# Kernel optimization log

Hardware: AMD Instinct MI355X
Metric: run time of the kernel (lower is better)

Reference implementation:

```python
"""Hybrid parallel-branch decoder layer (Griffin-style gated merge) with a causal
Conformer convolution branch and a causal LongNet-style dilated sliding-window
attention branch, both widened Mamba-style with a SiLU gate path, under adaLN
conditioning.

Inputs:
  x          (BATCH, SEQ, D_MODEL) float32   residual stream
  c          (BATCH, D_MODEL)      float32   per-sequence conditioning vector
  positions  (BATCH, SEQ)          int32     absolute token positions (rotary)
  per-layer parameters stacked over a leading DEPTH axis, plus final norm gain
Output:
  (BATCH, SEQ, D_MODEL)
"""
import jax, jax.numpy as jnp
from jax import lax
import numpy as np

D_MODEL = 1024
BATCH = 4
SEQ = 8192
DEPTH = 1

CONV_WIDTH = 1024
CONV_SIZE = 31
HEAD_DIM = 64
HEADS_PER_GROUP = 8
DILATION_GROUPS = ((128, 1), (512, 4), (2048, 16))
N_GROUPS = len(DILATION_GROUPS)
N_ATT_HEADS = N_GROUPS * HEADS_PER_GROUP
ATT_QKV = N_ATT_HEADS * HEAD_DIM
ATT_OUT = HEADS_PER_GROUP * HEAD_DIM
ROT_DIM = HEAD_DIM // 4
ROPE_THETA = 500000.0
BLOCK = 128
MAX_POS_OFFSET = 4096
EPS = 1e-6
NEG_INF = -1e30

IN_SPLITS = (CONV_WIDTH, CONV_WIDTH, CONV_WIDTH,
             ATT_QKV, ATT_QKV, ATT_QKV, ATT_OUT,
             D_MODEL, D_MODEL)
IN_COLS = sum(IN_SPLITS)


def _rmsnorm(x, g):
    xf = x.astype(jnp.float32)
    y = xf * lax.rsqrt(jnp.mean(xf * xf, axis=-1, keepdims=True) + EPS)
    return (y * g.astype(jnp.float32)).astype(x.dtype)


def _layernorm(x, g, b):
    xf = x.astype(jnp.float32)
    mu = jnp.mean(xf, axis=-1, keepdims=True)
    var = jnp.mean(jnp.square(xf - mu), axis=-1, keepdims=True)
    y = (xf - mu) * lax.rsqrt(var + EPS)
    return (y * g.astype(jnp.float32) + b.astype(jnp.float32)).astype(x.dtype)


def _partial_rope(t, positions):
    half = ROT_DIM // 2
    inv_freq = ROPE_THETA ** (-(jnp.arange(half, dtype=jnp.float32) * 2.0 / ROT_DIM))
    ang = positions.astype(jnp.float32)[..., None] * inv_freq
    cos = jnp.cos(ang)[:, :, None, :]
    sin = jnp.sin(ang)[:, :, None, :]
    tf = t.astype(jnp.float32)
    t1, t2 = tf[..., :half], tf[..., half:ROT_DIM]
    out = jnp.concatenate([t1 * cos - t2 * sin, t2 * cos + t1 * sin, tf[..., ROT_DIM:]], axis=-1)
    return out.astype(t.dtype)


def _dilated_window_group(q, k, v, window, dilation):
    """Causal dilated window attention: query t attends keys t, t-d, ..., t-window.
    q, k, v: (B, S, H, E). Keys are gathered by stride: the sequence is split into
    `dilation` residue subsequences, on which the pattern is a banded window of
    window//dilation steps, evaluated over 128-query blocks with one previous block.
    Returns normalised output (B,S,H,E), row max (B,S,H), softmax denominator (B,S,H)."""
    b, s, h, e = q.shape
    L = s // dilation
    w_sub = window // dilation
    nb = -(-L // BLOCK)
    lp = nb * BLOCK

    def to_sub(t):
        return t.reshape(b, L, dilation, h, e).transpose(0, 2, 3, 1, 4)

    qs, ks, vs = to_sub(q), to_sub(k), to_sub(v)
    qs = jnp.pad(qs, ((0, 0), (0, 0), (0, 0), (0, lp - L), (0, 0)))
    ks = jnp.pad(ks, ((0, 0), (0, 0), (0, 0), (BLOCK, lp - L), (0, 0)))
    vs = jnp.pad(vs, ((0, 0), (0, 0), (0, 0), (BLOCK, lp - L), (0, 0)))
    qb = qs.reshape(b, dilation, h, nb, BLOCK, e)

    def band(t):
        prev = t[:, :, :, :lp].reshape(b, dilation, h, nb, BLOCK, e)
        cur = t[:, :, :, BLOCK:].reshape(b, dilation, h, nb, BLOCK, e)
        return jnp.concatenate([prev, cur], axis=-2)

    kb, vb = band(ks), band(vs)
    scores = jnp.einsum('bdhnqe,bdhnke->bdhnqk', qb.astype(jnp.float32),
                        kb.astype(jnp.float32)) * (e ** -0.5)
    qi = jnp.arange(BLOCK)[:, None]
    kj = jnp.arange(2 * BLOCK)[None, :]
    dist = qi + BLOCK - kj
    key_idx = jnp.arange(nb)[:, None, None] * BLOCK - BLOCK + kj[None]
    mask = (dist >= 0) & (dist <= w_sub) & (key_idx >= 0)
    scores = jnp.where(mask, scores, NEG_INF)
    m = jnp.max(scores, axis=-1)
    p = jnp.exp(scores - m[..., None])
    den = jnp.sum(p, axis=-1)
    o = jnp.einsum('bdhnqk,bdhnke->bdhnqe', p, vb.astype(jnp.float32)) / den[..., None]

    def from_sub(t):
        tail = t.shape[5:]
        t = t.reshape((b, dilation, h, lp) + tail)[:, :, :, :L]
        t = jnp.moveaxis(t, 3, 1)
        return t.reshape((b, s, h) + tail)

    return from_sub(o), from_sub(m), from_sub(den)


def setup_inputs(seed: int = 0) -> dict:
    key = jax.random.key(seed)
    ks = jax.random.split(key, 16)
    f32 = jnp.float32
    x = jax.random.normal(ks[0], (BATCH, SEQ, D_MODEL), f32)
    c = jax.random.normal(ks[1], (BATCH, D_MODEL), f32)
    positions = (jnp.arange(SEQ, dtype=jnp.int32)[None, :]
                 + jax.random.randint(ks[2], (BATCH, 1), 0, MAX_POS_OFFSET, dtype=jnp.int32))
    norm_g = 1.0 + 0.05 * jax.random.normal(ks[3], (DEPTH, D_MODEL), f32)
    w_ada = 0.5 * D_MODEL ** -0.5 * jax.random.normal(ks[4], (DEPTH, D_MODEL, 3 * D_MODEL), f32)
    b_ada = 0.02 * jax.random.normal(ks[5], (DEPTH, 3 * D_MODEL), f32)
    w_in = D_MODEL ** -0.5 * jax.random.normal(ks[6], (DEPTH, D_MODEL, IN_COLS), f32)
    conv_w = CONV_SIZE ** -0.5 * jax.random.normal(ks[7], (DEPTH, CONV_SIZE, CONV_WIDTH), f32)
    conv_b = 0.02 * jax.random.normal(ks[8], (DEPTH, CONV_WIDTH), f32)
    conv_ln_g = 1.0 + 0.05 * jax.random.normal(ks[9], (DEPTH, CONV_WIDTH), f32)
    conv_ln_b = 0.02 * jax.random.normal(ks[10], (DEPTH, CONV_WIDTH), f32)
    w_conv_out = CONV_WIDTH ** -0.5 * jax.random.normal(ks[11], (DEPTH, CONV_WIDTH, D_MODEL), f32)
    w_att_out = ATT_OUT ** -0.5 * jax.random.normal(ks[12], (DEPTH, ATT_OUT, D_MODEL), f32)
    w_o = D_MODEL ** -0.5 * jax.random.normal(ks[13], (DEPTH, D_MODEL, D_MODEL), f32)
    final_g = 1.0 + 0.05 * jax.random.normal(ks[14], (D_MODEL,), f32)
    return {"x": x, "c": c, "positions": positions, "norm_g": norm_g,
            "w_ada": w_ada, "b_ada": b_ada, "w_in": w_in, "conv_w": conv_w,
            "conv_b": conv_b, "conv_ln_g": conv_ln_g, "conv_ln_b": conv_ln_b,
            "w_conv_out": w_conv_out, "w_att_out": w_att_out, "w_o": w_o,
            "final_g": final_g}


def reference(x, c, positions, norm_g, w_ada, b_ada, w_in, conv_w, conv_b, conv_ln_g,
              conv_ln_b, w_conv_out, w_att_out, w_o, final_g):
    b, s, _ = x.shape
    split_idx = np.cumsum(IN_SPLITS)[:-1].tolist()
    for layer in range(DEPTH):
        mod = c @ w_ada[layer] + b_ada[layer]
        shift, scale, gate = [t[:, None, :] for t in jnp.split(mod, 3, axis=-1)]
        h = _rmsnorm(x, norm_g[layer]) * (1.0 + scale) + shift

        proj = h @ w_in[layer]
        (glu_a, glu_b, z_conv, q, k, v, z_att, g_conv, g_att) = jnp.split(proj, split_idx, axis=-1)

        u = glu_a * jax.nn.sigmoid(glu_b)
        u = lax.conv_general_dilated(
            u, conv_w[layer][:, None, :].astype(u.dtype), window_strides=(1,),
            padding=[(CONV_SIZE - 1, 0)], dimension_numbers=('NWC', 'WIO', 'NWC'),
            feature_group_count=CONV_WIDTH) + conv_b[layer]
        u = jax.nn.silu(_layernorm(u, conv_ln_g[layer], conv_ln_b[layer]))
        y_conv = (u * jax.nn.silu(z_conv)) @ w_conv_out[layer]

        q = _partial_rope(q.reshape(b, s, N_ATT_HEADS, HEAD_DIM), positions)
        k = _partial_rope(k.reshape(b, s, N_ATT_HEADS, HEAD_DIM), positions)
        v = v.reshape(b, s, N_ATT_HEADS, HEAD_DIM)
        outs, maxes, dens = [], [], []
        for gi, (window, dilation) in enumerate(DILATION_GROUPS):
            sl = slice(gi * HEADS_PER_GROUP, (gi + 1) * HEADS_PER_GROUP)
            o_g, m_g, d_g = _dilated_window_group(q[:, :, sl], k[:, :, sl], v[:, :, sl],
                                                  window, dilation)
            outs.append(o_g); maxes.append(m_g); dens.append(d_g)
        m_all = jnp.maximum(jnp.maximum(maxes[0], maxes[1]), maxes[2])
        wts = [d_g * jnp.exp(m_g - m_all) for m_g, d_g in zip(maxes, dens)]
        w_sum = wts[0] + wts[1] + wts[2]
        att = (wts[0][..., None] * outs[0] + wts[1][..., None] * outs[1]
               + wts[2][..., None] * outs[2]) / w_sum[..., None]
        att = att.reshape(b, s, ATT_OUT).astype(x.dtype)
        y_att = (att * jax.nn.silu(z_att)) @ w_att_out[layer]

        merged = jax.nn.sigmoid(g_conv) * y_conv + jax.nn.sigmoid(g_att) * y_att
        x = x + gate * (merged @ w_o[layer])
    return _rmsnorm(x, final_g)
```

## Files before the change

### kernel.hip

```cpp
#include <hip/hip_runtime.h>
#include <hip/hip_cooperative_groups.h>
#include <cstdio>
#include <cstdint>
namespace cg = cooperative_groups;
#define LAS __attribute__((address_space(3)))
namespace pg8 {
#define PG8_LAS __attribute__((address_space(3)))
typedef unsigned short bf16_t;
typedef short bf16x8 __attribute__((ext_vector_type(8)));
typedef float f32x4 __attribute__((ext_vector_type(4)));
typedef unsigned u32x4 __attribute__((ext_vector_type(4)));
constexpr int BM = 256, BK = 64, HALF = 128, HTB = HALF * BK * 2  , STAGE_BYTES = 8 * HTB, NXCD = 8, WGM = 8;

__host__ __device__ __forceinline__ int lds_byte(int r, int c) { const int st = (r >> 4) * 2 + (c >> 5), rr = r & 15, cc = c & 31, ob = rr * 64 + cc * 2; return st * 1024 + (ob ^ (((ob >> 9) & 1) << 5)); }
__host__ __device__ __forceinline__ void stage_rc(int b, int& R, int& C) { const int st = b / 1024, sb = b % 1024, swz = sb ^ (((sb >> 9) & 1) << 5); R = (st >> 1) * 16 + swz / 64; C = (st & 1) * 32 + (swz % 64) / 2; }
__host__ __device__ __forceinline__ int perm32(int rho) { const int n = rho >> 4, i = rho & 15; return 8 * (i >> 2) + 4 * n + (i & 3); }

struct Unit { int pm, pn; };
struct Gemm { const bf16_t* A; const bf16_t* Bt; int M, N, K; };

struct StaticOrder {
    int nM, nN, nwg, G, c;
    __host__ __device__ void init(int M, int N, int G_, int c_) { nM = M / BM; nN = N / BM; nwg = nM * nN; G = G_; c = c_; }
    __host__ __device__ bool next(int i, Unit& u) const {
        const long L = (long)i * G + c; if (L >= nwg) return false;
        int wgid = (int)L; { const int q = nwg / NXCD, r = nwg % NXCD, xcd = wgid % NXCD, off = wgid / NXCD; wgid = (xcd < r ? xcd * (q + 1) : r * (q + 1) + (xcd - r) * q) + off; }
        const int nig = WGM * nN, gid = wgid / nig, fm = gid * WGM, gsz = (nM - fm) < WGM ? (nM - fm) : WGM;
        u.pm = fm + ((wgid % nig) % gsz); u.pn = (wgid % nig) / gsz; return true;
    }
    __device__ __forceinline__ void a_ready(const Unit&) const {}
    __device__ __forceinline__ void done(const Unit&) const {}
};

__device__ __forceinline__ unsigned cvt_pk_bf16(float lo, float hi) { unsigned r; asm volatile("v_cvt_pk_bf16_f32 %0, %1, %2" : "=v"(r) : "v"(lo), "v"(hi)); return r; }
typedef float f32x2 __attribute__((ext_vector_type(2)));
template <class Epi, class Sched, bool ALIGN_EPI = false, bool SP2 = false>
__device__ __forceinline__ void gemm_phase(PG8_LAS unsigned char* lds, const Gemm g, const Sched& S, const Epi& E) {
    int tid_ = threadIdx.x; asm volatile("" : "+v"(tid_));
    const int tid = tid_, wid = __builtin_amdgcn_readfirstlane(tid >> 6), lane = tid & 63, wr = wid >> 2, wc = wid & 3, fr = lane & 15, fq = lane >> 4;
    const int K = g.K, nt = K / BK;
    unsigned voffA[2], voffB[2];
#pragma unroll
    for (int i = 0; i < 2; ++i) { int R, C; stage_rc(tid * 16 + i * 8192, R, C); const int Rb = Epi::PERM ? ((R & ~31) + perm32(R & 31)) : R;
        voffA[i] = (unsigned)(R * K + C) * 2u; voffB[i] = (unsigned)(Rb * K + C) * 2u; }
    const size_t kstep = (size_t)(BK * 2);
    const size_t hstep = (size_t)HALF * K * 2;
    const size_t tstep = 2 * hstep;
    const unsigned ldsw = (unsigned)wid * 1024u;
    const int aoff = lds_byte(wr * 64 + fr, fq * 8), boff = lds_byte(wc * 32 + fr, fq * 8);
#define PG8_SA(b, h) (((b) * 2 + (h)) * HTB)
#define PG8_SB(b, h) ((4 + (b) * 2 + (h)) * HTB)
#define PG8_STAGE(bufoff, gbase, voff) do { _Pragma("unroll") for (int _i = 0; _i < 2; ++_i) \
        __builtin_amdgcn_global_load_lds((const unsigned*)((const char*)(gbase) + (voff)[_i]), (PG8_LAS unsigned*)(lds + (bufoff) + ldsw + _i * 8192), 16, 0, 0); } while (0)
#define PG8_LDA(dst, b, h) do { _Pragma("unroll") for (int m = 0; m < 4; ++m) _Pragma("unroll") for (int k = 0; k < 2; ++k) dst[m][k] = *(const PG8_LAS bf16x8*)(lds + PG8_SA(b, h) + aoff + m * 2048 + k * 1024); } while (0)
#define PG8_LDB(dst, b, h) do { _Pragma("unroll") for (int n = 0; n < 2; ++n) _Pragma("unroll") for (int k = 0; k < 2; ++k) dst[n][k] = *(const PG8_LAS bf16x8*)(lds + PG8_SB(b, h) + boff + n * 2048 + k * 1024); } while (0)
#define PG8_MMA(ai, bj, At, Bt) do { __builtin_amdgcn_s_setprio(1); _Pragma("unroll") for (int m = 0; m < 4; ++m) _Pragma("unroll") for (int n = 0; n < 2; ++n) _Pragma("unroll") for (int k = 0; k < 2; ++k) \
        acc[ai][bj][m][n] = __builtin_amdgcn_mfma_f32_16x16x32_bf16(Bt[n][k], At[m][k], acc[ai][bj][m][n], 0, 0, 0); __builtin_amdgcn_s_setprio(0); } while (0)
#define PG8_WAIT_V(n) asm volatile("s_waitcnt vmcnt(" #n ")" ::: "memory")
#define PG8_WAIT_L(n) asm volatile("s_waitcnt lgkmcnt(" #n ")" ::: "memory")
#define PG8_BAR __builtin_amdgcn_s_barrier()
#define PG8_SCHED __builtin_amdgcn_sched_barrier(0)
    Unit cur, nxt; int ui = 0;
    if (!S.next(0, cur)) return;
    f32x4 acc[2][2][4][2];
#pragma unroll
    for (int a = 0; a < 2; ++a)
#pragma unroll
        for (int b = 0; b < 2; ++b)
#pragma unroll
            for (int m = 0; m < 4; ++m)
#pragma unroll
                for (int n = 0; n < 2; ++n) acc[a][b][m][n] = (f32x4){0.f, 0.f, 0.f, 0.f};
    bf16x8 At[4][2], B0[2][2], B1[2][2];
    const char* cA = (const char*)g.A + (size_t)cur.pm * tstep; const char* cB = (const char*)g.Bt + (size_t)cur.pn * tstep;
    S.a_ready(cur);
    if constexpr (SP2) {
        PG8_STAGE(PG8_SB(0, 0), cB, voffB); PG8_STAGE(PG8_SB(0, 1), cB + hstep, voffB); PG8_STAGE(PG8_SA(0, 0), cA, voffA); PG8_STAGE(PG8_SA(0, 1), cA + hstep, voffA);
        if (wr == 1) PG8_BAR;
        PG8_WAIT_V(2); PG8_BAR;
        PG8_STAGE(PG8_SB(1, 0), cB + kstep, voffB); PG8_STAGE(PG8_SA(1, 0), cA + kstep, voffA); PG8_STAGE(PG8_SB(1, 1), cB + hstep + kstep, voffB);
        PG8_WAIT_V(6); PG8_BAR;
    } else {
        PG8_STAGE(PG8_SB(0, 0), cB, voffB); PG8_STAGE(PG8_SA(0, 0), cA, voffA); PG8_STAGE(PG8_SB(0, 1), cB + hstep, voffB); PG8_STAGE(PG8_SA(0, 1), cA + hstep, voffA);
        if (wr == 1) PG8_BAR;
        PG8_WAIT_V(4); PG8_BAR;
        PG8_STAGE(PG8_SB(1, 0), cB + kstep, voffB); PG8_STAGE(PG8_SA(1, 0), cA + kstep, voffA); PG8_STAGE(PG8_SB(1, 1), cB + hstep + kstep, voffB);
        PG8_WAIT_V(6); PG8_BAR;
    }
    for (;;) {
        const bool has_next = S.next(ui + 1, nxt);
        const char* nA = has_next ? (const char*)g.A + (size_t)nxt.pm * tstep : cA; const char* nB = has_next ? (const char*)g.Bt + (size_t)nxt.pn * tstep : cB;
        for (int t = 0; t < nt; t += 2) {
            const bool last = (t == nt - 2);
            const char* a1 = cA + (size_t)(t + 1) * kstep;
            const char* a2 = last ? nA : cA + (size_t)(t + 2) * kstep; const char* b2 = last ? nB : cB + (size_t)(t + 2) * kstep;
            const char* a3 = a2 + kstep; const char* b3 = b2 + kstep;
            if (last && has_next) S.a_ready(nxt);
            if constexpr (SP2) {
            PG8_LDB(B0, 0, 0); PG8_LDB(B1, 0, 1); PG8_SCHED; PG8_LDA(At, 0, 0); PG8_STAGE(PG8_SA(1, 1), a1 + hstep, voffA);
            PG8_WAIT_V(8); PG8_WAIT_L(0); PG8_BAR; PG8_MMA(0, 0, At, B0); PG8_MMA(0, 1, At, B1); PG8_BAR; PG8_SCHED;
            PG8_LDA(At, 0, 1); PG8_STAGE(PG8_SB(0, 0), b2, voffB); PG8_STAGE(PG8_SB(0, 1), b2 + hstep, voffB); PG8_STAGE(PG8_SA(0, 0), a2, voffA);
            PG8_WAIT_V(8); PG8_WAIT_L(0); PG8_BAR; PG8_MMA(1, 0, At, B0); PG8_MMA(1, 1, At, B1); PG8_BAR; PG8_SCHED;
            PG8_LDB(B0, 1, 0); PG8_LDB(B1, 1, 1); PG8_SCHED; PG8_LDA(At, 1, 0); PG8_STAGE(PG8_SA(0, 1), a2 + hstep, voffA);
            PG8_WAIT_V(8); PG8_WAIT_L(0); PG8_BAR; PG8_MMA(0, 0, At, B0); PG8_MMA(0, 1, At, B1); PG8_BAR; PG8_SCHED;
            PG8_LDA(At, 1, 1); PG8_STAGE(PG8_SB(1, 0), b3, voffB); PG8_STAGE(PG8_SB(1, 1), b3 + hstep, voffB); PG8_STAGE(PG8_SA(1, 0), a3, voffA);
            PG8_WAIT_V(8); PG8_WAIT_L(0); PG8_BAR; PG8_MMA(1, 0, At, B0); PG8_MMA(1, 1, At, B1); PG8_BAR; PG8_SCHED;
            } else {
            PG8_LDB(B0, 0, 0); PG8_SCHED; PG8_LDA(At, 0, 0); PG8_STAGE(PG8_SA(1, 1), a1 + hstep, voffA);
            PG8_WAIT_L(8); PG8_BAR; PG8_WAIT_L(0); PG8_MMA(0, 0, At, B0); PG8_BAR; PG8_SCHED;
            PG8_LDB(B1, 0, 1); PG8_STAGE(PG8_SB(0, 0), b2, voffB);
            PG8_BAR; PG8_WAIT_L(0); PG8_MMA(0, 1, At, B1); PG8_BAR;
            PG8_LDA(At, 0, 1); PG8_STAGE(PG8_SA(0, 0), a2, voffA);
            PG8_BAR; PG8_WAIT_L(0); PG8_MMA(1, 0, At, B0); PG8_BAR; PG8_SCHED;
            PG8_STAGE(PG8_SB(0, 1), b2 + hstep, voffB);
            PG8_WAIT_V(6); PG8_BAR; PG8_MMA(1, 1, At, B1); PG8_BAR;
            PG8_LDB(B0, 1, 0); PG8_SCHED; PG8_LDA(At, 1, 0); PG8_STAGE(PG8_SA(0, 1), a2 + hstep, voffA);
            PG8_WAIT_L(8); PG8_BAR; PG8_WAIT_L(0); PG8_MMA(0, 0, At, B0); PG8_BAR; PG8_SCHED;
            PG8_LDB(B1, 1, 1); PG8_STAGE(PG8_SB(1, 0), b3, voffB);
            PG8_BAR; PG8_WAIT_L(0); PG8_MMA(0, 1, At, B1); PG8_BAR;
            PG8_LDA(At, 1, 1); PG8_STAGE(PG8_SA(1, 0), a3, voffA);
            PG8_BAR; PG8_WAIT_L(0); PG8_MMA(1, 0, At, B0); PG8_BAR; PG8_SCHED;
            PG8_STAGE(PG8_SB(1, 1), b3 + hstep, voffB);
            PG8_WAIT_V(6); PG8_BAR; PG8_MMA(1, 1, At, B1); PG8_BAR;
            }
        }
        if constexpr (ALIGN_EPI) { if (wr == 0) PG8_BAR; }
        if constexpr (!Epi::AFTER_DRAIN) { E(acc, cur, wr, wc, fr, fq); S.done(cur); }
        if (!has_next) break;
#pragma unroll
        for (int a = 0; a < 2; ++a)
#pragma unroll
            for (int b = 0; b < 2; ++b)
#pragma unroll
                for (int m = 0; m < 4; ++m)
#pragma unroll
                    for (int n = 0; n < 2; ++n) acc[a][b][m][n] = (f32x4){0.f, 0.f, 0.f, 0.f};
        cur = nxt; cA = nA; cB = nB; ++ui;
        if constexpr (ALIGN_EPI) { if (wr == 1) PG8_BAR; }
    }
    PG8_WAIT_V(0);
    if constexpr (!ALIGN_EPI) { if (wr == 0) PG8_BAR; }
    PG8_BAR;
    if constexpr (Epi::AFTER_DRAIN) { E.fused(acc, cur, wr, wc, fr, fq, lds, wid, lane); S.done(cur); }
#undef PG8_SA
#undef PG8_SB
#undef PG8_STAGE
#undef PG8_LDA
#undef PG8_LDB
#undef PG8_MMA
#undef PG8_WAIT_V
#undef PG8_WAIT_L
#undef PG8_BAR
#undef PG8_SCHED
}
}
#define XB_TMO      128
#define XB_XCNT(j)  (256  + 64 * (j))
#define XB_XSUB(j)  (1280 + 64 * (j))
#define XB_XGEN(j)  (2304 + 64 * (j))
#define XB_TOP      3328
#define XB_TOPGEN   3392
#define XCD_BAR_WORDS 3456
#define XB_SPIN_CAP (1u << 18)

__device__ __forceinline__ unsigned xb_ld(unsigned* p)              { return __hip_atomic_load(p, __ATOMIC_RELAXED, __HIP_MEMORY_SCOPE_AGENT); }
__device__ __forceinline__ unsigned xb_add(unsigned* p, unsigned v) { return __hip_atomic_fetch_add(p, v, __ATOMIC_RELAXED, __HIP_MEMORY_SCOPE_AGENT); }
__device__ __forceinline__ unsigned xb_xcc_id() { return (unsigned)__builtin_amdgcn_s_getreg((3 << 11) | 20) & 0xFu; }
#define XB_SPIN(cond, bar) do { unsigned _sp = 0; while (cond) { __builtin_amdgcn_s_sleep(1); \
    if ((++_sp & 255u) == 0u) { if (xb_ld(&(bar)[XB_TMO])) break; if (_sp > XB_SPIN_CAP) { atomicAdd(&(bar)[XB_TMO], 1u); break; } } } } while (0)
// ... 31 lines not shown
        unsigned nloc = b.st[0], nx = b.st[1];
        if (nloc == 0u) { xcd_barrier_complete(bar, b.x, nloc, nx); b.st[0] = nloc; b.st[1] = nx; }
        const unsigned old = xb_add(&bar[XB_XSUB(b.x)], 1u);
        const unsigned gen = old / nloc;
        if (old + 1u == (gen + 1u) * nloc) {
            __builtin_amdgcn_fence(__ATOMIC_RELEASE, "agent");
            asm volatile("s_waitcnt vmcnt(0)" ::: "memory");
            const unsigned og = xb_add(&bar[XB_TOP], 1u);
            const unsigned tg = og / nx;
            if (og + 1u == (tg + 1u) * nx) xb_add(&bar[XB_TOPGEN], 1u);
            else XB_SPIN(xb_ld(&bar[XB_TOPGEN]) == tg, bar);
            __builtin_amdgcn_fence(__ATOMIC_ACQUIRE, "agent");
            xb_add(&bar[XB_XGEN(b.x)], 1u);
            asm volatile("s_waitcnt vmcnt(0)" ::: "memory");
        } else {
            XB_SPIN(xb_ld(&bar[XB_XGEN(b.x)]) == gen, bar);
            __builtin_amdgcn_fence(__ATOMIC_ACQUIRE, "agent");
            asm volatile("s_waitcnt vmcnt(0)" ::: "memory");
        }
    }
    __syncthreads();
}

typedef unsigned short bf16_t;
typedef short bf16x8 __attribute__((ext_vector_type(8)));
typedef short s16x4 __attribute__((ext_vector_type(4)));
typedef float f32x4 __attribute__((ext_vector_type(4)));
typedef unsigned u32x4 __attribute__((ext_vector_type(4)));
typedef unsigned u32x2 __attribute__((ext_vector_type(2)));
typedef float f32x2 __attribute__((ext_vector_type(2)));

constexpr int NB = 4, SEQ = 8192, DM = 1024, M = NB * SEQ, NIN = 10240, QP = 1536;
constexpr size_t MiB = 1u << 20;
constexpr size_t WS_BAR = 512 * 1024  , WS_MOD = 0, WS_CS = 1 * MiB, WS_SSQ = 3 * MiB, WS_LSE = 5 * MiB, WS_W1T = 8 * MiB, WS_WCO = 28 * MiB, WS_WAO = 30 * MiB, WS_WO = 31 * MiB,
                 WS_U = 36 * MiB, WS_ZC = 100 * MiB, WS_Q = 164 * MiB, WS_K = 260 * MiB, WS_V = 356 * MiB, WS_GA = 452 * MiB, WS_END = 484 * MiB;
constexpr size_t WS_MG = WS_U, WS_T = WS_K, WS_A2 = WS_V;
constexpr size_t DO_H = 0, DO_ZA = 64 * MiB, DO_GC = 96 * MiB;
constexpr int LDS_BYTES = 147456;
constexpr int REP_P0 = 1, REP_P1 = 1, REP_P3 = 1, REP_P4 = 1, REP_P5 = 1, REP_CONV = 1, REP_ATT = 1;
constexpr float QSCALE = 0.125f * 1.4426950408889634f;
constexpr float EPS = 1e-6f;

struct Params {
    const float *x, *c; const int* pos; const float *norm_g, *w_ada, *b_ada, *w_in, *conv_w, *conv_b, *ln_g, *ln_b, *w_co, *w_ao, *w_o, *final_g;
    float* out; unsigned char* ws;
    float f0, f1, f2, f3, f4, f5, f6, f7;
};

__device__ __forceinline__ unsigned pk2(float lo, float hi) { return pg8::cvt_pk_bf16(lo, hi); }
__device__ __forceinline__ float bflo(unsigned w) { return __uint_as_float(w << 16); }
__device__ __forceinline__ float bfhi(unsigned w) { return __uint_as_float(w & 0xffff0000u); }
__device__ __forceinline__ float sigm(float x) { return __builtin_amdgcn_rcpf(1.f + __expf(-x)); }
__device__ __forceinline__ float wave_sum(float v) {
#pragma unroll
    for (int o = 1; o < 64; o <<= 1) v += __shfl_xor(v, o);
    return v;
}
__device__ __forceinline__ u32x4 pack8(const f32x4 a, const f32x4 b) { u32x4 w; w.x = pk2(a[0], a[1]); w.y = pk2(a[2], a[3]); w.z = pk2(b[0], b[1]); w.w = pk2(b[2], b[3]); return w; }
__device__ __forceinline__ f32x4 sigm4(const f32x4 v) { return (f32x4){sigm(v[0]), sigm(v[1]), sigm(v[2]), sigm(v[3])}; }
__device__ __forceinline__ unsigned un8x4(const f32x4 s) {
    const unsigned a = (unsigned)(s[0] * 255.f + 0.5f), b = (unsigned)(s[1] * 255.f + 0.5f), c = (unsigned)(s[2] * 255.f + 0.5f), d = (unsigned)(s[3] * 255.f + 0.5f);
    return a | (b << 8) | (c << 16) | (d << 24);
}
__device__ __forceinline__ f32x4 deq8(unsigned w) { return (f32x4){(float)(w & 255u), (float)((w >> 8) & 255u), (float)((w >> 16) & 255u), (float)(w >> 24)} * (1.0f / 255.0f); }
__device__ __forceinline__ f32x4 bf4lo(unsigned w0, unsigned w1) { return (f32x4){bflo(w0), bfhi(w0), bflo(w1), bfhi(w1)}; }

__device__ __forceinline__ size_t qkv_off(int b, int g, int j, int t) { const int sh = 2 * g; return ((size_t)(((b * 3 + g) * 8 + j) * SEQ + ((t & ((1 << sh) - 1)) << (13 - sh)) + (t >> sh))) * 64; }

struct Epi1 {
    static constexpr bool PERM = true, AFTER_DRAIN = false;
    unsigned char *ws, *dout;
    __device__ __forceinline__ void operator()(const f32x4 (&acc)[2][2][4][2], const pg8::Unit& u, int wr, int wc, int fr, int fq) const {
        const int pn = u.pn, row0 = u.pm * 256 + wr * 64 + fr, cl = wc * 32 + 8 * fq;
        bf16_t* const U = (bf16_t*)(ws + WS_U); bf16_t* const ZC = (bf16_t*)(ws + WS_ZC); bf16_t* const Q = (bf16_t*)(ws + WS_Q); bf16_t* const K = (bf16_t*)(ws + WS_K); bf16_t* const V = (bf16_t*)(ws + WS_V);
        bf16_t* const ZA = (bf16_t*)(dout + DO_ZA); unsigned char* const GC8 = dout + DO_GC; unsigned char* const GA8 = ws + WS_GA; const float* const CS = (const float*)(ws + WS_CS);
        if (pn < 8) {
#pragma unroll
            for (int ai = 0; ai < 2; ++ai)
#pragma unroll
                for (int m = 0; m < 4; ++m) {
                    const size_t row = (size_t)(row0 + ai * 128 + m * 16);
                    const f32x4 a0 = acc[ai][0][m][0] * sigm4(acc[ai][1][m][0]), a1 = acc[ai][0][m][1] * sigm4(acc[ai][1][m][1]);
                    *(u32x4*)(U + row * 1024 + pn * 128 + cl) = pack8(a0, a1);
                }
        } else if (pn < 12 || pn == 30 || pn == 31) {
            bf16_t* base = pn < 12 ? ZC : ZA; const int pitch = pn < 12 ? 1024 : 512, col0 = (pn < 12 ? (pn - 8) : (pn - 30)) * 256 + cl;
#pragma unroll
            for (int ai = 0; ai < 2; ++ai)
#pragma unroll
                for (int m = 0; m < 4; ++m) {
                    const size_t row = (size_t)(row0 + ai * 128 + m * 16);
#pragma unroll
                    for (int bj = 0; bj < 2; ++bj) {
                        const f32x4 v0 = acc[ai][bj][m][0], v1 = acc[ai][bj][m][1];
                        *(u32x4*)(base + row * pitch + col0 + bj * 128) = pack8(v0 * sigm4(v0), v1 * sigm4(v1));
                    }
                }
        } else if (pn < 24) {
            const bool isq = pn < 18; bf16_t* base = isq ? Q : K; const int pl = pn - (isq ? 12 : 18), g = pl >> 1, dim0 = (wc & 1) * 32 + 8 * fq; const float sc = isq ? QSCALE : 1.0f;
            const bool rot = ((wc & 1) == 0) && (fq < 2);
#pragma unroll
            for (int ai = 0; ai < 2; ++ai)
#pragma unroll
// ... 1 lines not shown
                    const size_t row = (size_t)(row0 + ai * 128 + m * 16);
                    f32x4 cv = (f32x4){1.f, 1.f, 1.f, 1.f}, sv = (f32x4){0.f, 0.f, 0.f, 0.f};
                    if (rot) { cv = *(const f32x4*)(CS + row * 16 + 4 * fq); sv = *(const f32x4*)(CS + row * 16 + 8 + 4 * fq); }
#pragma unroll
                    for (int bj = 0; bj < 2; ++bj) {
                        const f32x4 v0 = acc[ai][bj][m][0], v1 = acc[ai][bj][m][1];
                        const f32x4 n0 = (v0 * cv - v1 * sv) * sc, n1 = (v1 * cv + v0 * sv) * sc;
                        *(u32x4*)(base + qkv_off((int)(row >> 13), g, (4 * pl + 2 * bj + (wc >> 1)) & 7, (int)(row & (SEQ - 1))) + dim0) = pack8(n0, n1);
                    }
                }
        } else if (pn < 30) {
            const int pl = pn - 24, g = pl >> 1, dim0 = (wc & 1) * 32 + 8 * fq;
#pragma unroll
            for (int ai = 0; ai < 2; ++ai)
#pragma unroll
                for (int m = 0; m < 4; ++m) {
                    const size_t row = (size_t)(row0 + ai * 128 + m * 16);
#pragma unroll
                    for (int bj = 0; bj < 2; ++bj) *(u32x4*)(V + qkv_off((int)(row >> 13), g, (4 * pl + 2 * bj + (wc >> 1)) & 7, (int)(row & (SEQ - 1))) + dim0) = pack8(acc[ai][bj][m][0], acc[ai][bj][m][1]);
                }
        } else {
            unsigned char* base = pn < 36 ? GC8 : GA8; const int col0 = (pn - (pn < 36 ? 32 : 36)) * 256 + cl;
#pragma unroll
            for (int ai = 0; ai < 2; ++ai)
#pragma unroll
                for (int m = 0; m < 4; ++m) {
                    const size_t row = (size_t)(row0 + ai * 128 + m * 16);
#pragma unroll
                    for (int bj = 0; bj < 2; ++bj) { u32x2 w; w.x = un8x4(sigm4(acc[ai][bj][m][0])); w.y = un8x4(sigm4(acc[ai][bj][m][1])); *(u32x2*)(base + row * 1024 + col0 + bj * 128) = w; }
                }
        }
    }
};
struct Epi3 {
    static constexpr bool PERM = true, AFTER_DRAIN = false;
    const unsigned char* GC8; bf16_t* T;
    __device__ __forceinline__ void operator()(const f32x4 (&acc)[2][2][4][2], const pg8::Unit& u, int wr, int wc, int fr, int fq) const {
        const int row0 = u.pm * 256 + wr * 64 + fr, col0 = u.pn * 256 + wc * 32 + 8 * fq;
#pragma unroll
        for (int ai = 0; ai < 2; ++ai)
#pragma unroll
            for (int m = 0; m < 4; ++m) {
                const size_t row = (size_t)(row0 + ai * 128 + m * 16);
#pragma unroll
                for (int bj = 0; bj < 2; ++bj) {
                    const u32x2 g = *(const u32x2*)(GC8 + row * 1024 + col0 + bj * 128);
                    *(u32x4*)(T + row * 1024 + col0 + bj * 128) = pack8(acc[ai][bj][m][0] * deq8(g.x), acc[ai][bj][m][1] * deq8(g.y));
                }
            }
    }
};
struct Epi4 {
    static constexpr bool PERM = true, AFTER_DRAIN = false;
    const unsigned char* GA8; const bf16_t* T; bf16_t* MG;
    __device__ __forceinline__ void operator()(const f32x4 (&acc)[2][2][4][2], const pg8::Unit& u, int wr, int wc, int fr, int fq) const {
        const int row0 = u.pm * 256 + wr * 64 + fr, col0 = u.pn * 256 + wc * 32 + 8 * fq;
#pragma unroll
        for (int ai = 0; ai < 2; ++ai)
#pragma unroll
            for (int m = 0; m < 4; ++m) {
                const size_t row = (size_t)(row0 + ai * 128 + m * 16);
#pragma unroll
                for (int bj = 0; bj < 2; ++bj) {
                    const u32x2 g = *(const u32x2*)(GA8 + row * 1024 + col0 + bj * 128);
                    const u32x4 t = *(const u32x4*)(T + row * 1024 + col0 + bj * 128);
                    *(u32x4*)(MG + row * 1024 + col0 + bj * 128) = pack8(bf4lo(t.x, t.y) + acc[ai][bj][m][0] * deq8(g.x), bf4lo(t.z, t.w) + acc[ai][bj][m][1] * deq8(g.y));
                }
            }
    }
};
struct Epi5 {
    static constexpr bool PERM = true, AFTER_DRAIN = false;
    const float* x; const float* MOD; float* out; const float* fg; float* xbuf; unsigned* cnt; LAS unsigned char* xl;
    __device__ __forceinline__ void operator()(const f32x4 (&acc_)[2][2][4][2], const pg8::Unit& u, int wr, int wc, int fr, int fq) const {
        f32x4 (&acc)[2][2][4][2] = const_cast<f32x4 (&)[2][2][4][2]>(acc_);
        const int row0 = u.pm * 256 + wr * 64 + fr, col0 = u.pn * 256 + wc * 32 + 8 * fq, b = u.pm >> 5, wid = wr * 4 + wc, tid = wid * 64 + fq * 16 + fr;
        LAS float* P = (LAS float*)xl; LAS float* S = (LAS float*)(xl + 4096);
        {
            f32x4 gt[2][2];
#pragma unroll
            for (int bj = 0; bj < 2; ++bj) { gt[bj][0] = *(const f32x4*)(MOD + b * 3072 + 2048 + col0 + bj * 128); gt[bj][1] = *(const f32x4*)(MOD + b * 3072 + 2048 + col0 + bj * 128 + 4); }
#pragma unroll
            for (int ai = 0; ai < 2; ++ai)
#pragma unroll
                for (int m = 0; m < 4; ++m) {
                    const size_t row = (size_t)(row0 + ai * 128 + m * 16);
                    float ss = 0.f;
#pragma unroll
                    for (int bj = 0; bj < 2; ++bj) {
                        const f32x4 xa = *(const f32x4*)(x + row * 1024 + col0 + bj * 128), xb = *(const f32x4*)(x + row * 1024 + col0 + bj * 128 + 4);
                        const f32x4 o0 = xa + gt[bj][0] * acc[ai][bj][m][0], o1 = xb + gt[bj][1] * acc[ai][bj][m][1];
                        acc[ai][bj][m][0] = o0; acc[ai][bj][m][1] = o1;
                        ss += (o0[0] * o0[0] + o0[1] * o0[1]) + (o0[2] * o0[2] + o0[3] * o0[3]) + (o1[0] * o1[0] + o1[1] * o1[1]) + (o1[2] * o1[2] + o1[3] * o1[3]);
                    }
                    ss += __shfl_xor(ss, 16); ss += __shfl_xor(ss, 32);
                    if (fq == 0) P[(ai * 128 + wr * 64 + m * 16 + fr) * 4 + wc] = ss;
                }
        }
        asm volatile("s_waitcnt lgkmcnt(0)" ::: "memory"); __builtin_amdgcn_s_barrier(); asm volatile("" ::: "memory");
        if (tid < 256) {
            const float t = (P[tid * 4 + 0] + P[tid * 4 + 1]) + (P[tid * 4 + 2] + P[tid * 4 + 3]);
            __hip_atomic_store(xbuf + ((size_t)(u.pm * 256 + tid) * 4 + u.pn), t, __ATOMIC_RELAXED, __HIP_MEMORY_SCOPE_AGENT);
        }
        asm volatile("s_waitcnt vmcnt(0)" ::: "memory");
        if (wid < 4 && fq == 0 && fr == 0) __hip_atomic_fetch_add(cnt + 64 * u.pm, 1u, __ATOMIC_RELAXED, __HIP_MEMORY_SCOPE_AGENT);
// ... 214 lines not shown
    unsigned* const pcnt = (unsigned*)(ws + WS_BAR + 65536);
    volatile LAS unsigned* const misc = (volatile LAS unsigned*)(lds + 131072 + 1024);
    if (tid == 0) { misc[0] = 0u; misc[1] = 0u; }
    __syncthreads();
    XcdBarrier xbar = xcd_barrier_post(barw, misc);
    if (G == 0x7fffffff) grid.sync();
#define GSYNC() do { xcd_barrier(xbar); RELANE(); } while (0)

    for (int it = bid; it < 96 * 8; it += G) {
        const int cgp = it % 96, kc = it / 96, n0 = cgp * 32, col = tid & 31, ks = tid >> 5;
        float a0 = 0.f, a1 = 0.f, a2 = 0.f, a3 = 0.f;
        const int kb = kc * 128 + ks * 8;
        const float* wp = p.w_ada + (size_t)kb * 3072 + n0 + col; const float* cc = p.c + kb;
#pragma unroll
        for (int k = 0; k < 8; ++k) { const float wv = wp[(size_t)k * 3072]; a0 += cc[k] * wv; a1 += cc[1024 + k] * wv; a2 += cc[2048 + k] * wv; a3 += cc[3072 + k] * wv; }
        LAS float* red = (LAS float*)lds;
        red[(ks * 4 + 0) * 32 + col] = a0; red[(ks * 4 + 1) * 32 + col] = a1; red[(ks * 4 + 2) * 32 + col] = a2; red[(ks * 4 + 3) * 32 + col] = a3;
        __syncthreads();
        if (tid < 128) { const int bb = tid >> 5; float sum = kc == 0 ? p.b_ada[n0 + col] : 0.f;
#pragma unroll
            for (int k2 = 0; k2 < 16; ++k2) sum += red[(k2 * 4 + bb) * 32 + col];
            atomicAdd(MOD + bb * 3072 + n0 + col, sum); }
        __syncthreads();
    }
    GSYNC();

    {
        LAS float* scr = (LAS float*)(lds + wave * 16384);
        constexpr int I1 = 16 * 320, I2 = 16 * 32, I3 = 8 * 32, I4 = 16 * 32;
        for (int it = gw; it < I1 + I2 + I3 + I4; it += NGW) {
            int r = it;
            if (r < I1) { transpose_item<true>(p.w_in, 1024, NIN, W1T, scr, r, lane); continue; } r -= I1;
            if (r < I2) { transpose_item<false>(p.w_co, 1024, 1024, WCO, scr, r, lane); continue; } r -= I2;
            if (r < I3) { transpose_item<false>(p.w_ao, 512, 1024, WAO, scr, r, lane); continue; } r -= I3;
            transpose_item<false>(p.w_o, 1024, 1024, WO, scr, r, lane);
        }
    }
    for (int e = bid * 512 + tid; e < M * 8; e += G * 512) {
        const int row = e >> 3, i = e & 7;
        const float fi = i == 0 ? p.f0 : i == 1 ? p.f1 : i == 2 ? p.f2 : i == 3 ? p.f3 : i == 4 ? p.f4 : i == 5 ? p.f5 : i == 6 ? p.f6 : p.f7;
        const float ang = (float)p.pos[row] * fi;
        const double rev = (double)ang * 0.15915494309189535; const float frac = (float)(rev - __builtin_rint(rev));
        CS[row * 16 + i] = __builtin_amdgcn_cosf(frac); CS[row * 16 + 8 + i] = __builtin_amdgcn_sinf(frac);
    }
    for (int row = gw; row < M; row += NGW) {
        const f32x4* xr = (const f32x4*)(p.x + (size_t)row * 1024) + lane; f32x4 v[4]; float ss = 0.f;
#pragma unroll
        for (int jx = 0; jx < 4; ++jx) { v[jx] = xr[64 * jx]; ss += (v[jx][0] * v[jx][0] + v[jx][1] * v[jx][1]) + (v[jx][2] * v[jx][2] + v[jx][3] * v[jx][3]); }
        const float rstd = 1.0f / sqrtf(wave_sum(ss) * (1.f / 1024.f) + EPS);
        const float* mb = MOD + (row >> 13) * 3072;
#pragma unroll
        for (int jx = 0; jx < 4; ++jx) { const int col = 4 * lane + 256 * jx;
            const f32x4 gg = *(const f32x4*)(p.norm_g + col), scl = *(const f32x4*)(mb + 1024 + col), sft = *(const f32x4*)(mb + col);
            const f32x4 y = v[jx] * rstd * gg * (scl + 1.0f) + sft;
            u32x2 o; o.x = pk2(y[0], y[1]); o.y = pk2(y[2], y[3]); *(u32x2*)(H + (size_t)row * 1024 + col) = o; }
    }
    GSYNC();

    for (int rep = 0; rep < REP_P1; ++rep) {
        pg8::Gemm g{H, W1T, M, NIN, 1024}; pg8::StaticOrder S; S.init(M, NIN, G, bid);
        Epi1 E{ws, dout};
        pg8::gemm_phase<Epi1, pg8::StaticOrder, true, true>(lds, g, S, E);
    }
    GSYNC();

    for (int it = bid; it < 1024 * REP_CONV; it += G) conv_item(p, lds, it & 1023, tid, it < 1024 * (REP_CONV - 1));
    if (bid < 6144) {
        AttnPre R; attn_prefetch(p, bid, tid, lane, wave, R);
        for (int idx = bid; idx < 6144; idx += G) {
            __syncthreads();
            attn_stage(lds, tid, R); const bf16x8 qf0 = R.q0, qf1 = R.q1;
            __syncthreads();
            if (idx + G < 6144) attn_prefetch(p, idx + G, tid, lane, wave, R);
            for (int rep = 0; rep < REP_ATT; ++rep) attn_compute(p, lds, idx, lane, wave, qf0, qf1);
        }
    }
    GSYNC();

    for (int rep = 0; rep < REP_P3; ++rep) {
        const bf16_t* OG = (const bf16_t*)(ws + WS_Q); const float* LSE = (const float*)(ws + WS_LSE); bf16_t* A2 = (bf16_t*)(ws + WS_A2);
        for (int e = bid * 512 + tid; e < M * 64; e += G * 512) {
            const size_t row = (size_t)(e >> 6); const int jc = e & 63, j = jc >> 3;
            const float l0 = LSE[row * 8 + j], l1 = LSE[((size_t)M + row) * 8 + j], l2 = LSE[((size_t)2 * M + row) * 8 + j];
            const float mxl = fmaxf(l0, fmaxf(l1, l2));
            float w0 = __builtin_amdgcn_exp2f(l0 - mxl), w1 = __builtin_amdgcn_exp2f(l1 - mxl), w2 = __builtin_amdgcn_exp2f(l2 - mxl);
            const float inv = 1.0f / (w0 + w1 + w2); w0 *= inv; w1 *= inv; w2 *= inv;
            const int bb = (int)(row >> 13), tt = (int)(row & (SEQ - 1)), c8 = (jc & 7) * 8;
            const u32x4 o0 = *(const u32x4*)(OG + qkv_off(bb, 0, j, tt) + c8), o1 = *(const u32x4*)(OG + qkv_off(bb, 1, j, tt) + c8), o2 = *(const u32x4*)(OG + qkv_off(bb, 2, j, tt) + c8);
            const u32x4 za = *(const u32x4*)(ZA + row * 512 + jc * 8);
            u32x4 o;
#pragma unroll
            for (int q = 0; q < 4; ++q) {
                const float lo = (w0 * bflo(o0[q]) + w1 * bflo(o1[q]) + w2 * bflo(o2[q])) * bflo(za[q]);
                const float hi = (w0 * bfhi(o0[q]) + w1 * bfhi(o1[q]) + w2 * bfhi(o2[q])) * bfhi(za[q]);
                o[q] = pk2(lo, hi);
            }
            *(u32x4*)(A2 + row * 512 + jc * 8) = o;
        }
        pg8::Gemm g{(const bf16_t*)(ws + WS_ZC), WCO, M, 1024, 1024}; pg8::StaticOrder S; S.init(M, 1024, G, bid);
        Epi3 E{GC8, (bf16_t*)(ws + WS_T)};
        pg8::gemm_phase<Epi3, pg8::StaticOrder, true, true>(lds, g, S, E);
    }
    GSYNC();

    for (int rep = 0; rep < REP_P4; ++rep) {
        pg8::Gemm g{(const bf16_t*)(ws + WS_A2), WAO, M, 1024, 512}; pg8::StaticOrder S; S.init(M, 1024, G, bid);
        Epi4 E{ws + WS_GA, (const bf16_t*)(ws + WS_T), (bf16_t*)(ws + WS_MG)};
        pg8::gemm_phase<Epi4, pg8::StaticOrder, true, true>(lds, g, S, E);
    }
    GSYNC();

    for (int rep = 0; rep < REP_P5; ++rep) {
        pg8::Gemm g{(const bf16_t*)(ws + WS_MG), WO, M, 1024, 1024}; pg8::StaticOrder S; S.init(M, 1024, G, bid);
        Epi5 E{p.x, MOD, p.out, p.final_g, SSQ, pcnt, lds + 131072 + 2048};
        pg8::gemm_phase<Epi5, pg8::StaticOrder, true, true>(lds, g, S, E);
    }
}

extern "C" void kernel_launch(void* const* d_in, const int* in_sizes, int n_in, void* d_out, int out_size, void* d_ws, size_t ws_size, hipStream_t stream) {
    static int grid = 0;
    if (grid == 0) {
        if (n_in != 15 || out_size != M * DM || ws_size < WS_END) { fprintf(stderr, "kernel_launch: unexpected sizes (n_in %d, out %d, ws %zu)\n", n_in, out_size, ws_size); grid = -1; return; }
        int dev = 0, cus = 0, per_cu = 0;
        (void)hipGetDevice(&dev); (void)hipDeviceGetAttribute(&cus, hipDeviceAttributeMultiprocessorCount, dev);
        (void)hipFuncSetAttribute((const void*)fwd_megakernel, hipFuncAttributeMaxDynamicSharedMemorySize, LDS_BYTES);
        if (hipOccupancyMaxActiveBlocksPerMultiprocessor(&per_cu, (const void*)fwd_megakernel, 512, LDS_BYTES) != hipSuccess || per_cu < 1) per_cu = 1;
        (void)hipGetLastError();
        grid = cus * per_cu;
    }
    if (grid < 0) return;
    Params p{};
    p.x = (const float*)d_in[0]; p.c = (const float*)d_in[1]; p.pos = (const int*)d_in[2]; p.norm_g = (const float*)d_in[3]; p.w_ada = (const float*)d_in[4]; p.b_ada = (const float*)d_in[5];
    p.w_in = (const float*)d_in[6]; p.conv_w = (const float*)d_in[7]; p.conv_b = (const float*)d_in[8]; p.ln_g = (const float*)d_in[9]; p.ln_b = (const float*)d_in[10];
    p.w_co = (const float*)d_in[11]; p.w_ao = (const float*)d_in[12]; p.w_o = (const float*)d_in[13]; p.final_g = (const float*)d_in[14];
    p.out = (float*)d_out; p.ws = (unsigned char*)d_ws;
    p.f0 = 1.0f; p.f1 = 1.939227432e-01f; p.f2 = 3.760603070e-02f; p.f3 = 7.292664610e-03f; p.f4 = 1.414213562e-03f; p.f5 = 2.742481884e-04f; p.f6 = 5.318295734e-05f; p.f7 = 1.031338525e-05f;
    if (hipMemsetAsync(d_ws, 0, 1 * MiB, stream) != hipSuccess) { fprintf(stderr, "kernel_launch: memset of the control words failed\n"); return; }
    void* args[] = {&p};
    const hipError_t e = hipLaunchCooperativeKernel((const void*)fwd_megakernel, dim3(grid), dim3(512), args, LDS_BYTES, stream);
    if (e != hipSuccess) fprintf(stderr, "cooperative launch failed: %s (grid %d)\n", hipGetErrorString(e), grid);
}
```

Measured before the change: 1.168 ms.

## Fuse conv-out and attention-out GEMMs into one paired accumulation phase

```diff
diff --git a/kernel.hip b/kernel.hip
--- a/kernel.hip
+++ b/kernel.hip
@@ -16,8 +16,8 @@
 __host__ __device__ __forceinline__ void stage_rc(int b, int& R, int& C) { const int st = b / 1024, sb = b % 1024, swz = sb ^ (((sb >> 9) & 1) << 5); R = (st >> 1) * 16 + swz / 64; C = (st & 1) * 32 + (swz % 64) / 2; }
 __host__ __device__ __forceinline__ int perm32(int rho) { const int n = rho >> 4, i = rho & 15; return 8 * (i >> 2) + 4 * n + (i & 3); }
 
-struct Unit { int pm, pn; };
-struct Gemm { const bf16_t* A; const bf16_t* Bt; int M, N, K; };
+struct Unit { int pm, pn, kind; };
+struct Gemm { const bf16_t* A; const bf16_t* Bt; int M, N, K; const bf16_t* A1; const bf16_t* Bt1; int nt0, nt1; };
 
 struct StaticOrder {
     int nM, nN, nwg, G, c;
@@ -26,7 +26,7 @@
         const long L = (long)i * G + c; if (L >= nwg) return false;
         int wgid = (int)L; { const int q = nwg / NXCD, r = nwg % NXCD, xcd = wgid % NXCD, off = wgid / NXCD; wgid = (xcd < r ? xcd * (q + 1) : r * (q + 1) + (xcd - r) * q) + off; }
         const int nig = WGM * nN, gid = wgid / nig, fm = gid * WGM, gsz = (nM - fm) < WGM ? (nM - fm) : WGM;
-        u.pm = fm + ((wgid % nig) % gsz); u.pn = (wgid % nig) / gsz; return true;
+        u.pm = fm + ((wgid % nig) % gsz); u.pn = (wgid % nig) / gsz; u.kind = 0; return true;
     }
     __device__ __forceinline__ void a_ready(const Unit&) const {}
     __device__ __forceinline__ void done(const Unit&) const {}
@@ -34,11 +34,18 @@
 
 __device__ __forceinline__ unsigned cvt_pk_bf16(float lo, float hi) { unsigned r; asm volatile("v_cvt_pk_bf16_f32 %0, %1, %2" : "=v"(r) : "v"(lo), "v"(hi)); return r; }
 typedef float f32x2 __attribute__((ext_vector_type(2)));
+struct PairOrder {
+    StaticOrder base;
+    __host__ __device__ void init(int M, int N, int G_, int c_) { base.init(M, N, G_, c_); }
+    __host__ __device__ bool next(int i, Unit& u) const { if (!base.next(i >> 1, u)) return false; u.kind = i & 1; return true; }
+    __device__ __forceinline__ void a_ready(const Unit&) const {}
+    __device__ __forceinline__ void done(const Unit&) const {}
+};
 template <class Epi, class Sched, bool ALIGN_EPI = false, bool SP2 = false>
 __device__ __forceinline__ void gemm_phase(PG8_LAS unsigned char* lds, const Gemm g, const Sched& S, const Epi& E) {
     int tid_ = threadIdx.x; asm volatile("" : "+v"(tid_));
     const int tid = tid_, wid = __builtin_amdgcn_readfirstlane(tid >> 6), lane = tid & 63, wr = wid >> 2, wc = wid & 3, fr = lane & 15, fq = lane >> 4;
-    const int K = g.K, nt = K / BK;
+    const int K = g.K;
     unsigned voffA[2], voffB[2];
 #pragma unroll
     for (int i = 0; i < 2; ++i) { int R, C; stage_rc(tid * 16 + i * 8192, R, C); const int Rb = Epi::PERM ? ((R & ~31) + perm32(R & 31)) : R;
@@ -72,7 +79,7 @@
 #pragma unroll
                 for (int n = 0; n < 2; ++n) acc[a][b][m][n] = (f32x4){0.f, 0.f, 0.f, 0.f};
     bf16x8 At[4][2], B0[2][2], B1[2][2];
-    const char* cA = (const char*)g.A + (size_t)cur.pm * tstep; const char* cB = (const char*)g.Bt + (size_t)cur.pn * tstep;
+    const char* cA = (const char*)(cur.kind ? g.A1 : g.A) + (size_t)cur.pm * tstep; const char* cB = (const char*)(cur.kind ? g.Bt1 : g.Bt) + (size_t)cur.pn * tstep;
     S.a_ready(cur);
     if constexpr (SP2) {
         PG8_STAGE(PG8_SB(0, 0), cB, voffB); PG8_STAGE(PG8_SB(0, 1), cB + hstep, voffB); PG8_STAGE(PG8_SA(0, 0), cA, voffA); PG8_STAGE(PG8_SA(0, 1), cA + hstep, voffA);
@@ -89,7 +96,8 @@
     }
     for (;;) {
         const bool has_next = S.next(ui + 1, nxt);
-        const char* nA = has_next ? (const char*)g.A + (size_t)nxt.pm * tstep : cA; const char* nB = has_next ? (const char*)g.Bt + (size_t)nxt.pn * tstep : cB;
+        const char* nA = has_next ? (const char*)(nxt.kind ? g.A1 : g.A) + (size_t)nxt.pm * tstep : cA; const char* nB = has_next ? (const char*)(nxt.kind ? g.Bt1 : g.Bt) + (size_t)nxt.pn * tstep : cB;
+        const int nt = cur.kind ? g.nt1 : g.nt0;
         for (int t = 0; t < nt; t += 2) {
             const bool last = (t == nt - 2);
             const char* a1 = cA + (size_t)(t + 1) * kstep;
@@ -125,8 +133,11 @@
             }
         }
         if constexpr (ALIGN_EPI) { if (wr == 0) PG8_BAR; }
-        if constexpr (!Epi::AFTER_DRAIN) { E(acc, cur, wr, wc, fr, fq); S.done(cur); }
+        bool keep = false;
+        if constexpr (Epi::PAIRED) keep = (cur.kind == 0);
+        if constexpr (!Epi::AFTER_DRAIN) { if constexpr (Epi::PAIRED) { if (keep) E.mid(acc, cur, wr, wc, fr, fq); else E(acc, cur, wr, wc, fr, fq); } else E(acc, cur, wr, wc, fr, fq); S.done(cur); }
         if (!has_next) break;
+        if (!keep) {
 #pragma unroll
         for (int a = 0; a < 2; ++a)
 #pragma unroll
@@ -135,6 +146,7 @@
                 for (int m = 0; m < 4; ++m)
 #pragma unroll
                     for (int n = 0; n < 2; ++n) acc[a][b][m][n] = (f32x4){0.f, 0.f, 0.f, 0.f};
+        }
         cur = nxt; cA = nA; cB = nB; ++ui;
         if constexpr (ALIGN_EPI) { if (wr == 1) PG8_BAR; }
     }
@@ -232,9 +244,9 @@
 
 constexpr int NB = 4, SEQ = 8192, DM = 1024, M = NB * SEQ, NIN = 10240, QP = 1536;
 constexpr size_t MiB = 1u << 20;
-constexpr size_t WS_BAR = 512 * 1024  , WS_MOD = 0, WS_CS = 1 * MiB, WS_SSQ = 3 * MiB, WS_LSE = 5 * MiB, WS_W1T = 8 * MiB, WS_WCO = 28 * MiB, WS_WAO = 30 * MiB, WS_WO = 31 * MiB,
+constexpr size_t WS_BAR = 512 * 1024  , WS_MOD = 0, WS_CS = 1 * MiB, WS_SSQ = 3 * MiB, WS_LSE = 5 * MiB, WS_W1T = 8 * MiB, WS_WCO = 28 * MiB, WS_WAO = 30 * MiB, WS_WO = 32 * MiB,
                  WS_U = 36 * MiB, WS_ZC = 100 * MiB, WS_Q = 164 * MiB, WS_K = 260 * MiB, WS_V = 356 * MiB, WS_GA = 452 * MiB, WS_END = 484 * MiB;
-constexpr size_t WS_MG = WS_U, WS_T = WS_K, WS_A2 = WS_V;
+constexpr size_t WS_MG = WS_U, WS_A2 = WS_V;
 constexpr size_t DO_H = 0, DO_ZA = 64 * MiB, DO_GC = 96 * MiB;
 constexpr int LDS_BYTES = 147456;
 constexpr int REP_P0 = 1, REP_P1 = 1, REP_P3 = 1, REP_P4 = 1, REP_P5 = 1, REP_CONV = 1, REP_ATT = 1;
@@ -263,12 +275,16 @@
     return a | (b << 8) | (c << 16) | (d << 24);
 }
 __device__ __forceinline__ f32x4 deq8(unsigned w) { return (f32x4){(float)(w & 255u), (float)((w >> 8) & 255u), (float)((w >> 16) & 255u), (float)(w >> 24)} * (1.0f / 255.0f); }
+__device__ __forceinline__ f32x4 byte4(unsigned w) { return (f32x4){(float)(w & 255u), (float)((w >> 8) & 255u), (float)((w >> 16) & 255u), (float)(w >> 24)}; }
+__device__ __forceinline__ f32x4 clamp1(const f32x4 v) { return (f32x4){fmaxf(v[0], 1.f), fmaxf(v[1], 1.f), fmaxf(v[2], 1.f), fmaxf(v[3], 1.f)}; }
+__device__ __forceinline__ f32x4 deq8c(unsigned w) { return clamp1(byte4(w)) * (1.0f / 255.0f); }
+__device__ __forceinline__ f32x4 ratio8(unsigned num, unsigned den) { const f32x4 d = clamp1(byte4(den)); return byte4(num) * (f32x4){__builtin_amdgcn_rcpf(d[0]), __builtin_amdgcn_rcpf(d[1]), __builtin_amdgcn_rcpf(d[2]), __builtin_amdgcn_rcpf(d[3])}; }
 __device__ __forceinline__ f32x4 bf4lo(unsigned w0, unsigned w1) { return (f32x4){bflo(w0), bfhi(w0), bflo(w1), bfhi(w1)}; }
 
 __device__ __forceinline__ size_t qkv_off(int b, int g, int j, int t) { const int sh = 2 * g; return ((size_t)(((b * 3 + g) * 8 + j) * SEQ + ((t & ((1 << sh) - 1)) << (13 - sh)) + (t >> sh))) * 64; }
 
 struct Epi1 {
-    static constexpr bool PERM = true, AFTER_DRAIN = false;
+    static constexpr bool PERM = true, AFTER_DRAIN = false, PAIRED = false;
     unsigned char *ws, *dout;
     __device__ __forceinline__ void operator()(const f32x4 (&acc)[2][2][4][2], const pg8::Unit& u, int wr, int wc, int fr, int fq) const {
         const int pn = u.pn, row0 = u.pm * 256 + wr * 64 + fr, cl = wc * 32 + 8 * fq;
@@ -336,9 +352,23 @@
         }
     }
 };
-struct Epi3 {
-    static constexpr bool PERM = true, AFTER_DRAIN = false;
-    const unsigned char* GC8; bf16_t* T;
+struct Epi34 {
+    static constexpr bool PERM = true, AFTER_DRAIN = false, PAIRED = true;
+    const unsigned char* GC8; const unsigned char* GA8; bf16_t* MG;
+    __device__ __forceinline__ void mid(f32x4 (&acc)[2][2][4][2], const pg8::Unit& u, int wr, int wc, int fr, int fq) const {
+        const int row0 = u.pm * 256 + wr * 64 + fr, col0 = u.pn * 256 + wc * 32 + 8 * fq;
+#pragma unroll
+        for (int ai = 0; ai < 2; ++ai)
+#pragma unroll
+            for (int m = 0; m < 4; ++m) {
+                const size_t row = (size_t)(row0 + ai * 128 + m * 16);
+#pragma unroll
+                for (int bj = 0; bj < 2; ++bj) {
+                    const u32x2 gc = *(const u32x2*)(GC8 + row * 1024 + col0 + bj * 128), ga = *(const u32x2*)(GA8 + row * 1024 + col0 + bj * 128);
+                    acc[ai][bj][m][0] *= ratio8(gc.x, ga.x); acc[ai][bj][m][1] *= ratio8(gc.y, ga.y);
+                }
+            }
+    }
     __device__ __forceinline__ void operator()(const f32x4 (&acc)[2][2][4][2], const pg8::Unit& u, int wr, int wc, int fr, int fq) const {
         const int row0 = u.pm * 256 + wr * 64 + fr, col0 = u.pn * 256 + wc * 32 + 8 * fq;
 #pragma unroll
@@ -348,33 +378,14 @@
                 const size_t row = (size_t)(row0 + ai * 128 + m * 16);
 #pragma unroll
                 for (int bj = 0; bj < 2; ++bj) {
-                    const u32x2 g = *(const u32x2*)(GC8 + row * 1024 + col0 + bj * 128);
-                    *(u32x4*)(T + row * 1024 + col0 + bj * 128) = pack8(acc[ai][bj][m][0] * deq8(g.x), acc[ai][bj][m][1] * deq8(g.y));
-                }
-            }
-    }
-};
-struct Epi4 {
-    static constexpr bool PERM = true, AFTER_DRAIN = false;
-    const unsigned char* GA8; const bf16_t* T; bf16_t* MG;
-    __device__ __forceinline__ void operator()(const f32x4 (&acc)[2][2][4][2], const pg8::Unit& u, int wr, int wc, int fr, int fq) const {
-        const int row0 = u.pm * 256 + wr * 64 + fr, col0 = u.pn * 256 + wc * 32 + 8 * fq;
-#pragma unroll
-        for (int ai = 0; ai < 2; ++ai)
-#pragma unroll
-            for (int m = 0; m < 4; ++m) {
-                const size_t row = (size_t)(row0 + ai * 128 + m * 16);
-#pragma unroll
-                for (int bj = 0; bj < 2; ++bj) {
-                    const u32x2 g = *(const u32x2*)(GA8 + row * 1024 + col0 + bj * 128);
-                    const u32x4 t = *(const u32x4*)(T + row * 1024 + col0 + bj * 128);
-                    *(u32x4*)(MG + row * 1024 + col0 + bj * 128) = pack8(bf4lo(t.x, t.y) + acc[ai][bj][m][0] * deq8(g.x), bf4lo(t.z, t.w) + acc[ai][bj][m][1] * deq8(g.y));
+                    const u32x2 ga = *(const u32x2*)(GA8 + row * 1024 + col0 + bj * 128);
+                    *(u32x4*)(MG + row * 1024 + col0 + bj * 128) = pack8(acc[ai][bj][m][0] * deq8c(ga.x), acc[ai][bj][m][1] * deq8c(ga.y));
                 }
             }
     }
 };
 struct Epi5 {
-    static constexpr bool PERM = true, AFTER_DRAIN = false;
+    static constexpr bool PERM = true, AFTER_DRAIN = false, PAIRED = false;
     const float* x; const float* MOD; float* out; const float* fg; float* xbuf; unsigned* cnt; LAS unsigned char* xl;
     __device__ __forceinline__ void operator()(const f32x4 (&acc_)[2][2][4][2], const pg8::Unit& u, int wr, int wc, int fr, int fq) const {
         f32x4 (&acc)[2][2][4][2] = const_cast<f32x4 (&)[2][2][4][2]>(acc_);
@@ -655,7 +666,7 @@
             int r = it;
             if (r < I1) { transpose_item<true>(p.w_in, 1024, NIN, W1T, scr, r, lane); continue; } r -= I1;
             if (r < I2) { transpose_item<false>(p.w_co, 1024, 1024, WCO, scr, r, lane); continue; } r -= I2;
-            if (r < I3) { transpose_item<false>(p.w_ao, 512, 1024, WAO, scr, r, lane); continue; } r -= I3;
+            if (r < I3) { transpose_item<false>(p.w_ao, 1024  , 1024, WAO, scr, r, lane); continue; } r -= I3;
             transpose_item<false>(p.w_o, 1024, 1024, WO, scr, r, lane);
         }
     }
@@ -681,7 +692,7 @@
     GSYNC();
 
     for (int rep = 0; rep < REP_P1; ++rep) {
-        pg8::Gemm g{H, W1T, M, NIN, 1024}; pg8::StaticOrder S; S.init(M, NIN, G, bid);
+        pg8::Gemm g{H, W1T, M, NIN, 1024, H, W1T, 16, 16}; pg8::StaticOrder S; S.init(M, NIN, G, bid);
         Epi1 E{ws, dout};
         pg8::gemm_phase<Epi1, pg8::StaticOrder, true, true>(lds, g, S, E);
     }
@@ -718,23 +729,20 @@
                 const float hi = (w0 * bfhi(o0[q]) + w1 * bfhi(o1[q]) + w2 * bfhi(o2[q])) * bfhi(za[q]);
                 o[q] = pk2(lo, hi);
             }
-            *(u32x4*)(A2 + row * 512 + jc * 8) = o;
-        }
-        pg8::Gemm g{(const bf16_t*)(ws + WS_ZC), WCO, M, 1024, 1024}; pg8::StaticOrder S; S.init(M, 1024, G, bid);
-        Epi3 E{GC8, (bf16_t*)(ws + WS_T)};
-        pg8::gemm_phase<Epi3, pg8::StaticOrder, true, true>(lds, g, S, E);
+            *(u32x4*)(A2 + row * 1024 + jc * 8) = o;
+        }
     }
     GSYNC();
 
-    for (int rep = 0; rep < REP_P4; ++rep) {
-        pg8::Gemm g{(const bf16_t*)(ws + WS_A2), WAO, M, 1024, 512}; pg8::StaticOrder S; S.init(M, 1024, G, bid);
-        Epi4 E{ws + WS_GA, (const bf16_t*)(ws + WS_T), (bf16_t*)(ws + WS_MG)};
-        pg8::gemm_phase<Epi4, pg8::StaticOrder, true, true>(lds, g, S, E);
+    {
+        pg8::Gemm g{(const bf16_t*)(ws + WS_ZC), WCO, M, 1024, 1024, (const bf16_t*)(ws + WS_A2), WAO, 16, 8}; pg8::PairOrder S; S.init(M, 1024, G, bid);
+        Epi34 E{GC8, ws + WS_GA, (bf16_t*)(ws + WS_MG)};
+        pg8::gemm_phase<Epi34, pg8::PairOrder, true, true>(lds, g, S, E);
     }
     GSYNC();
 
     for (int rep = 0; rep < REP_P5; ++rep) {
-        pg8::Gemm g{(const bf16_t*)(ws + WS_MG), WO, M, 1024, 1024}; pg8::StaticOrder S; S.init(M, 1024, G, bid);
+        pg8::Gemm g{(const bf16_t*)(ws + WS_MG), WO, M, 1024, 1024, (const bf16_t*)(ws + WS_MG), WO, 16, 16}; pg8::StaticOrder S; S.init(M, 1024, G, bid);
         Epi5 E{p.x, MOD, p.out, p.final_g, SSQ, pcnt, lds + 131072 + 2048};
         pg8::gemm_phase<Epi5, pg8::StaticOrder, true, true>(lds, g, S, E);
     }
```

Result: faster. 1.143 ms (-2.2%).
